# Kernel optimization log

Measured on AMD Instinct MI355X. Metric: run time of the kernel, lower is better.

## Reference

```python
"""One layer of a bidirectional hybrid encoder trunk with parallel head groups.

Inputs:
  x          (BATCH, SEQ, D_MODEL)  residual-stream input
  p          (DEPTH, BATCH, SEQ, 256) per-layer input embeddings
  parameters (see setup_inputs)
Output:
  (BATCH, SEQ, D_MODEL) final-RMSNormed residual stream.

Per layer: h_n = RMSNorm(h); one combined input projection -> column groups for
(A) 2-D neighbourhood attention heads (q,k,v,gate) and (B) bidirectional HGRN2
heads (q, forget_fwd, forget_bwd, input, gate). Each group output is head-wise
RMSNormed, multiplied by SiLU(gate), concatenated and sent through one output
projection; residual add; then a per-layer-embedding term gated by the residual
stream is added. One final RMSNorm.
"""
import jax, jax.numpy as jnp
from jax import lax
import numpy as np

D_MODEL = 1024
BATCH = 16
SEQ = 4096
DEPTH = 1

GRID_W = 64
MIX_WIDTH = D_MODEL
NA_WIDTH = MIX_WIDTH // 2
HG_WIDTH = MIX_WIDTH - NA_WIDTH
NA_HEADS = 8
NA_HEAD_DIM = NA_WIDTH // NA_HEADS
NA_ROWS = 8
NA_COLS = 16
NA_QCB = 16
NA_KCB = 2 * NA_QCB
HG_HEAD_DIM = 128
HG_HEADS = HG_WIDTH // HG_HEAD_DIM
HG_CHUNK = 64
PLE_DIM = 256
NORM_EPS = 1e-6
PROJ_WIDTHS = (NA_WIDTH, NA_WIDTH, NA_WIDTH, NA_WIDTH,
               HG_WIDTH, HG_WIDTH, HG_WIDTH, HG_WIDTH, HG_WIDTH)
PROJ_TOTAL = sum(PROJ_WIDTHS)


def rms_norm(x, g):
    xf = x.astype(jnp.float32)
    y = xf * lax.rsqrt(jnp.mean(xf * xf, axis=-1, keepdims=True) + NORM_EPS)
    return (y * g.astype(jnp.float32)).astype(x.dtype)


def group_rms_norm(x, g, n_heads):
    B, S, W = x.shape
    xh = x.reshape(B, S, n_heads, W // n_heads)
    gh = g.reshape(n_heads, W // n_heads)
    return rms_norm(xh, gh).reshape(B, S, W)


def neighborhood_attention(q, k, v, rpb):
    """2-D neighbourhood attention over the (ROWS, GRID_W) token grid.
    q, k, v: (B, S, NA_WIDTH); rpb: (NA_HEADS, 2*NA_ROWS-1, 2*NA_COLS-1).
    Each query attends to a clamped min(8,ROWS) x 16 window of keys."""
    B, S, _ = q.shape
    rows = S // GRID_W
    kh = min(NA_ROWS, rows)

    def to_grid(t):
        return t.reshape(B, rows, GRID_W, NA_HEADS, NA_HEAD_DIM).transpose(0, 3, 1, 2, 4)

    qg, kg, vg = to_grid(q), to_grid(k), to_grid(v)

    ncb = GRID_W // NA_QCB
    cols = np.arange(GRID_W)
    col_start = np.clip(cols - NA_COLS // 2, 0, GRID_W - NA_COLS)
    band_start = np.clip(np.arange(ncb) * NA_QCB - NA_COLS // 2, 0, GRID_W - NA_KCB)
    band_idx = band_start[:, None] + np.arange(NA_KCB)[None, :]
    qcol = cols.reshape(ncb, NA_QCB)[:, :, None]
    kcol = band_idx[:, None, :]
    cs = col_start.reshape(ncb, NA_QCB)[:, :, None]
    col_mask = (kcol >= cs) & (kcol < cs + NA_COLS)
    dc_idx = np.clip(kcol - qcol + NA_COLS - 1, 0, 2 * NA_COLS - 2)
    scale = NA_HEAD_DIM ** -0.5

    def row_block(r):
        rs = jnp.clip(r - kh // 2, 0, rows - kh)
        k_rows = lax.dynamic_slice_in_dim(kg, rs, kh, axis=2)
        v_rows = lax.dynamic_slice_in_dim(vg, rs, kh, axis=2)
        k_band = k_rows[:, :, :, band_idx, :]
        v_band = v_rows[:, :, :, band_idx, :]
        q_row = lax.dynamic_index_in_dim(qg, r, axis=2, keepdims=False)
        q_row = q_row.reshape(B, NA_HEADS, ncb, NA_QCB, NA_HEAD_DIM)
        s = jnp.einsum('bhnqd,bhinjd->bhnqij', q_row, k_band).astype(jnp.float32) * scale
        dr_idx = rs + jnp.arange(kh) - r + NA_ROWS - 1
        bias = rpb[:, dr_idx][:, :, dc_idx]
        bias = bias.transpose(0, 2, 3, 1, 4).astype(jnp.float32)
        s = jnp.where(col_mask[:, :, None, :], s + bias, -jnp.inf)
        shp = s.shape
        pr = jax.nn.softmax(s.reshape(shp[:-2] + (kh * NA_KCB,)), axis=-1).reshape(shp)
        o = jnp.einsum('bhnqij,bhinjd->bhnqd', pr.astype(v.dtype), v_band)
        return o.reshape(B, NA_HEADS, GRID_W, NA_HEAD_DIM)

    out = lax.map(row_block, jnp.arange(rows))
    return out.transpose(1, 0, 3, 2, 4).reshape(B, S, NA_WIDTH)


def _hgrn2_chunk_step(state, inp):
    qc, kc, vc, gc = inp
    C = qc.shape[2]
    b = jnp.cumsum(gc, axis=2)
    tri = jnp.tril(jnp.ones((C, C), dtype=bool))[:, :, None]
    inter = jnp.einsum('nhtk,nhkv->nhtv', qc * jnp.exp(b), state)
    diff = b[:, :, :, None, :] - b[:, :, None, :, :]
    decay = jnp.where(tri, jnp.exp(jnp.where(tri, diff, 0.0)), 0.0)
    scores = jnp.einsum('nhtk,nhsk,nhtsk->nhts', qc, kc, decay)
    intra = jnp.einsum('nhts,nhsv->nhtv', scores, vc)
    b_last = b[:, :, -1, :]
    new_state = jnp.exp(b_last)[..., None] * state + jnp.einsum(
        'nhsk,nhsv->nhkv', kc * jnp.exp(b_last[:, :, None, :] - b), vc)
    return new_state, inter + intra


def hgrn2_bidirectional(q_pre, f_pre_fwd, f_pre_bwd, i_in, lb):
    """HGRN2 with state expansion, one chunkwise scan per direction, summed.
    q_pre, f_pre_*, i_in: (B, S, HG_WIDTH); lb: (2, HG_WIDTH) lower bounds.
    Returns (B, S, HG_WIDTH) float32."""
    B, S, _ = q_pre.shape
    f32 = jnp.float32
    q = jax.nn.silu(q_pre.astype(f32))
    v = i_in.astype(f32)
    lbf = lb.astype(f32)[:, None, None, :]
    f = lbf + (1.0 - lbf) * jax.nn.sigmoid(jnp.stack([f_pre_fwd, f_pre_bwd]).astype(f32))
    logf = jnp.log(f)
    k = 1.0 - f
    qq = jnp.concatenate([q, jnp.flip(q, 1)], 0)
    kk = jnp.concatenate([k[0], jnp.flip(k[1], 1)], 0)
    vv = jnp.concatenate([v, jnp.flip(v, 1)], 0)
    gg = jnp.concatenate([logf[0], jnp.flip(logf[1], 1)], 0)
    nc = S // HG_CHUNK

    def chunks(t):
        t = t.reshape(2 * B, S, HG_HEADS, HG_HEAD_DIM).transpose(0, 2, 1, 3)
        return jnp.moveaxis(t.reshape(2 * B, HG_HEADS, nc, HG_CHUNK, HG_HEAD_DIM), 2, 0)

    state0 = jnp.zeros((2 * B, HG_HEADS, HG_HEAD_DIM, HG_HEAD_DIM), f32)
    _, o = lax.scan(_hgrn2_chunk_step, state0, (chunks(qq), chunks(kk), chunks(vv), chunks(gg)))
    o = jnp.moveaxis(o, 0, 2).reshape(2 * B, HG_HEADS, S, HG_HEAD_DIM)
    o = o[:B] + jnp.flip(o[B:], axis=2)
    return o.transpose(0, 2, 1, 3).reshape(B, S, HG_WIDTH)


def setup_inputs(seed: int = 0) -> dict:
    key = jax.random.key(seed)
    ks = jax.random.split(key, 13)
    f32 = jnp.float32
    x = jax.random.normal(ks[0], (BATCH, SEQ, D_MODEL), f32)
    p = jax.random.normal(ks[1], (DEPTH, BATCH, SEQ, PLE_DIM), f32)
    ln_mix = 1.0 + 0.02 * jax.random.normal(ks[2], (DEPTH, D_MODEL), f32)
    w_in = jax.random.normal(ks[3], (DEPTH, D_MODEL, PROJ_TOTAL), f32) * D_MODEL ** -0.5
    rpb = 0.1 * jax.random.normal(ks[4], (DEPTH, NA_HEADS, 2 * NA_ROWS - 1, 2 * NA_COLS - 1), f32)
    lb_logits = 0.5 * jax.random.normal(ks[5], (DEPTH + 1, 2, HG_WIDTH), f32)
    attn_norm = 1.0 + 0.02 * jax.random.normal(ks[6], (DEPTH, NA_WIDTH), f32)
    hgrn_norm = 1.0 + 0.02 * jax.random.normal(ks[7], (DEPTH, HG_WIDTH), f32)
    w_out = jax.random.normal(ks[8], (DEPTH, MIX_WIDTH, D_MODEL), f32) * MIX_WIDTH ** -0.5
    ln_ple = 1.0 + 0.02 * jax.random.normal(ks[9], (DEPTH, D_MODEL), f32)
    w_pg = jax.random.normal(ks[10], (DEPTH, D_MODEL, D_MODEL), f32) * D_MODEL ** -0.5
    w_pp = jax.random.normal(ks[11], (DEPTH, PLE_DIM, D_MODEL), f32) * PLE_DIM ** -0.5
    ln_final = 1.0 + 0.02 * jax.random.normal(ks[12], (D_MODEL,), f32)
    return {"x": x, "p": p, "ln_mix": ln_mix, "w_in": w_in, "rpb": rpb,
            "lb_logits": lb_logits, "attn_norm": attn_norm, "hgrn_norm": hgrn_norm,
            "w_out": w_out, "ln_ple": ln_ple, "w_pg": w_pg, "w_pp": w_pp,
            "ln_final": ln_final}


def reference(x, p, ln_mix, w_in, rpb, lb_logits, attn_norm, hgrn_norm, w_out,
              ln_ple, w_pg, w_pp, ln_final):
    lb_all = jnp.cumsum(jax.nn.softmax(lb_logits.astype(jnp.float32), axis=0), axis=0)
    split_at = list(np.cumsum(PROJ_WIDTHS)[:-1])
    h = x
    for layer in range(DEPTH):
        hn = rms_norm(h, ln_mix[layer])
        proj = hn @ w_in[layer]
        aq, ak, av, ag, hq, hf_f, hf_b, hi, hg = jnp.split(proj, split_at, axis=-1)
        a = neighborhood_attention(aq, ak, av, rpb[layer])
        a = group_rms_norm(a, attn_norm[layer], NA_HEADS) * jax.nn.silu(ag)
        r = hgrn2_bidirectional(hq, hf_f, hf_b, hi, lb_all[layer]).astype(h.dtype)
        r = group_rms_norm(r, hgrn_norm[layer], HG_HEADS) * jax.nn.silu(hg)
        h = h + jnp.concatenate([a, r], axis=-1) @ w_out[layer]
        gate = jax.nn.sigmoid(rms_norm(h, ln_ple[layer]) @ w_pg[layer])
        h = h + gate * (p[layer] @ w_pp[layer])
    return rms_norm(h, ln_final)
```

## Files before the change

kernel.hip:

```cpp
#include <hip/hip_runtime.h>
#include <hip/hip_cooperative_groups.h>
#include <cstdio>
namespace cg = cooperative_groups;

#ifndef N_LAUNCHES
#define N_LAUNCHES 1
#define PROBE_DUP -1
#endif

#define LAS __attribute__((address_space(3)))
typedef unsigned short bf16_t;
typedef short bf16x8 __attribute__((ext_vector_type(8)));
typedef float f32x2 __attribute__((ext_vector_type(2)));
typedef float f32x4 __attribute__((ext_vector_type(4)));
typedef float f32x16 __attribute__((ext_vector_type(16)));
typedef unsigned u32x2 __attribute__((ext_vector_type(2)));
typedef unsigned u32x4 __attribute__((ext_vector_type(4)));

constexpr int NTOK = 65536, DM = 1024, SEQ = 4096;
constexpr float EPS = 1e-6f;
constexpr size_t MiB = 1ull << 20;
constexpr size_t OFF_XB = 0, OFF_MIX = 0;
constexpr size_t OFF_Q = 128 * MiB, OFF_K = 192 * MiB, OFF_VT = 256 * MiB, OFF_SG = 320 * MiB, OFF_HQ = 384 * MiB;
constexpr size_t OFF_GF = 448 * MiB  , OFF_HIT = 576 * MiB, OFF_SHG = 640 * MiB;
// ... 160 lines not shown
            const char* a3 = a2 + kstep; const char* b3 = b2 + kstep;
            PG8_LDB(B0, 0, 0); PG8_SCHED; PG8_LDA(At, 0, 0); PG8_STAGE(PG8_SA(1, 1), a1 + hstep, voffA);
            PG8_WAIT_L(8); PG8_BAR; PG8_WAIT_L(0); PG8_MMA(0, 0, At, B0); PG8_BAR; PG8_SCHED;
            PG8_LDB(B1, 0, 1); PG8_STAGE(PG8_SB(0, 0), b2, voffB);
            PG8_BAR; PG8_WAIT_L(0); PG8_MMA(0, 1, At, B1); PG8_BAR;
            PG8_LDA(At, 0, 1); PG8_STAGE(PG8_SA(0, 0), a2, voffA);
            PG8_BAR; PG8_WAIT_L(0); PG8_MMA(1, 0, At, B0); PG8_BAR; PG8_SCHED;
            PG8_STAGE(PG8_SB(0, 1), b2 + hstep, voffB);
            PG8_WAIT_V(6); PG8_BAR; PG8_MMA(1, 1, At, B1); PG8_BAR;
            PG8_LDB(B0, 1, 0); PG8_SCHED; PG8_LDA(At, 1, 0); PG8_STAGE(PG8_SA(0, 1), a2 + hstep, voffA);
            PG8_WAIT_L(8); PG8_BAR; PG8_WAIT_L(0); PG8_MMA(0, 0, At, B0); PG8_BAR; PG8_SCHED;
            PG8_LDB(B1, 1, 1); PG8_STAGE(PG8_SB(1, 0), b3, voffB);
            PG8_BAR; PG8_WAIT_L(0); PG8_MMA(0, 1, At, B1); PG8_BAR;
            PG8_LDA(At, 1, 1); PG8_STAGE(PG8_SA(1, 0), a3, voffA);
            PG8_BAR; PG8_WAIT_L(0); PG8_MMA(1, 0, At, B0); PG8_BAR; PG8_SCHED;
            PG8_STAGE(PG8_SB(1, 1), b3 + hstep, voffB);
            PG8_WAIT_V(6); PG8_BAR; PG8_MMA(1, 1, At, B1); PG8_BAR;
        }
        E(acc, cur, wr, wc, fr, fq);
        if (!has_next) break;
#pragma unroll
        for (int a = 0; a < 2; ++a)
#pragma unroll
            for (int b = 0; b < 2; ++b)
#pragma unroll
                for (int m = 0; m < 4; ++m)
#pragma unroll
                    for (int n = 0; n < 2; ++n) acc[a][b][m][n] = (f32x4){0.f, 0.f, 0.f, 0.f};
        cur = nxt; cA = nA; cB = nB; ++ui;
    }
    PG8_WAIT_V(0);
    if (wr == 0) PG8_BAR;
    PG8_BAR;
#undef PG8_SA
#undef PG8_SB
#undef PG8_STAGE
#undef PG8_LDA
#undef PG8_LDB
#undef PG8_MMA
#undef PG8_WAIT_V
#undef PG8_WAIT_L
#undef PG8_BAR
#undef PG8_SCHED
}
struct PanelOrder {
    int panel, nN;
    __device__ bool next(int i, Unit& u) const { if (i >= nN) return false; u.pm = panel; u.pn = i; return true; }
};
}
using pg8::Unit;
typedef f32x4 AccT[2][2][4][2];

struct Epi1 {
    unsigned char* ws;
    static __device__ __forceinline__ bool swapped(const Unit& u) { const int grp = u.pn >> 1; return grp == 2 || grp == 7; }
    template <int GRP> __device__ __forceinline__ void run(const AccT& acc, const Unit& u, int wr, int wc, int fr, int fq) const {
        if constexpr (GRP == 2 || GRP == 7) {
            const int t00 = u.pm * 256 + wc * 32 + 8 * fq;
            const int b = t00 >> 12;
#pragma unroll
            for (int ai = 0; ai < 2; ++ai)
#pragma unroll
                for (int m = 0; m < 4; ++m) {
                    const int col = (u.pn & 1) * 256 + ai * 128 + wr * 64 + m * 16 + fr;
#pragma unroll
                    for (int bj = 0; bj < 2; ++bj) {
                        const int s = (t00 + bj * 128) & 4095;
                        float v[8];
#pragma unroll
                        for (int e = 0; e < 4; ++e) { v[e] = acc[ai][bj][m][0][e]; v[4 + e] = acc[ai][bj][m][1][e]; }
                        u32x4 w; w.x = pk2(v[0], v[1]); w.y = pk2(v[2], v[3]); w.z = pk2(v[4], v[5]); w.w = pk2(v[6], v[7]);
                        if constexpr (GRP == 2)
                            *(u32x4*)((bf16_t*)(ws + OFF_VT) + ((size_t)((b * 8 + (col >> 6)) * 64 + (s >> 6)) * 64 + (col & 63)) * 64 + (s & 63)) = w;
                        else
                            *(u32x4*)((bf16_t*)(ws + OFF_HIT) + ((size_t)(b * 512 + col)) * 4096 + s) = w;
                    }
                }
            return;
        }
        const int colg0 = (u.pn & 1) * 256 + wc * 32 + 8 * fq;
        const int row0 = u.pm * 256 + wr * 64 + fr;
        float lbv[16];
        if constexpr (GRP == 5 || GRP == 6) {
            const float* lb = (const float*)(ws + OFF_LB) + (GRP - 5) * 512 + colg0;
#pragma unroll
            for (int bj = 0; bj < 2; ++bj) {
                const f32x4 a = *(const f32x4*)(lb + bj * 128), b = *(const f32x4*)(lb + bj * 128 + 4);
#pragma unroll
                for (int e = 0; e < 4; ++e) { lbv[bj * 8 + e] = a[e]; lbv[bj * 8 + 4 + e] = b[e]; }
            }
        }
#pragma unroll
        for (int ai = 0; ai < 2; ++ai)
#pragma unroll
            for (int m = 0; m < 4; ++m) {
                const int row = row0 + ai * 128 + m * 16;
                const int b = row >> 12, s = row & 4095;
#pragma unroll
                for (int bj = 0; bj < 2; ++bj) {
                    const int col = colg0 + bj * 128;
                    float v[8];
#pragma unroll
                    for (int e = 0; e < 4; ++e) { v[e] = acc[ai][bj][m][0][e]; v[4 + e] = acc[ai][bj][m][1][e]; }
                    if constexpr (GRP == 7) {
                        bf16_t* base = (bf16_t*)(ws + OFF_HIT) + ((size_t)(b * 512 + col)) * 4096 + s;
#pragma unroll
                        for (int e = 0; e < 8; ++e) base[(size_t)e * 4096] = (bf16_t)(pk2(v[e], 0.f) & 0xffffu);
                    } else if constexpr (GRP == 2) {
                        bf16_t* base = (bf16_t*)(ws + OFF_VT) + ((size_t)((b * 8 + (col >> 6)) * 64 + (s >> 6)) * 64 + (col & 63)) * 64 + (s & 63);
#pragma unroll
                        for (int e = 0; e < 8; ++e) base[e * 64] = (bf16_t)(pk2(v[e], 0.f) & 0xffffu);
                    } else if constexpr (GRP <= 1) {
                        if constexpr (GRP == 0) {
#pragma unroll
                            for (int e = 0; e < 8; ++e) v[e] *= 0.18033688011112042f;
                        }
                        u32x4 w; w.x = pk2(v[0], v[1]); w.y = pk2(v[2], v[3]); w.z = pk2(v[4], v[5]); w.w = pk2(v[6], v[7]);
                        *(u32x4*)((bf16_t*)(ws + (GRP == 0 ? OFF_Q : OFF_K)) + ((size_t)(b * 8 + (col >> 6)) * 4096 + s) * 64 + (col & 63)) = w;
                    } else {
                        if constexpr (GRP == 3 || GRP == 8) {
                        } else if constexpr (GRP == 4) {
#pragma unroll
                            for (int e = 0; e < 8; ++e) v[e] = siluf_(v[e]);
                        } else {
#pragma unroll
                            for (int e = 0; e < 8; ++e) { const float l = lbv[bj * 8 + e]; v[e] = __builtin_amdgcn_logf(l + (1.0f - l) * sigmoidf_(v[e]));   }
                        }
                        constexpr size_t off = GRP == 3 ? OFF_SG : GRP == 4 ? OFF_HQ : GRP == 5 ? OFF_GF : GRP == 6 ? OFF_GF + 64 * MiB : OFF_SHG;
                        u32x4 w; w.x = pk2(v[0], v[1]); w.y = pk2(v[2], v[3]); w.z = pk2(v[4], v[5]); w.w = pk2(v[6], v[7]);
                        *(u32x4*)((bf16_t*)(ws + off) + (size_t)row * 512 + col) = w;
                    }
                }
            }
    }
// ... 145 lines not shown
    bf16_t* hfb; const bf16_t* pp; const bf16_t* hb; const LAS float* ss2l; LAS float* ss3l;
    __device__ __forceinline__ void operator()(const AccT& acc, const Unit& u, int wr, int wc, int fr, int fq) const {
        asm volatile("" : "+v"(fr), "+v"(fq));
        const int lrow0 = wr * 64 + fr, row0 = u.pm * 256 + lrow0, col0 = u.pn * 256 + wc * 32 + 8 * fq;
#pragma unroll
        for (int ai = 0; ai < 2; ++ai) {
            u32x4 hw[4][2], pw[4][2];
#pragma unroll
            for (int m = 0; m < 4; ++m)
#pragma unroll
                for (int bj = 0; bj < 2; ++bj) {
                    const size_t o = (size_t)(row0 + ai * 128 + m * 16) * 1024 + col0 + bj * 128;
                    hw[m][bj] = *(const u32x4*)(hb + o); pw[m][bj] = *(const u32x4*)(pp + o);
                }
#pragma unroll
            for (int m = 0; m < 4; ++m) {
                const int lrow = lrow0 + ai * 128 + m * 16, row = u.pm * 256 + lrow;
                const float rs = rsqrtf(ss2l[lrow] * (1.0f / 1024.0f) + EPS);
                float s2 = 0.f;
#pragma unroll
                for (int bj = 0; bj < 2; ++bj) {
                    const size_t o = (size_t)row * 1024 + col0 + bj * 128;
                    const u32x4 q = pw[m][bj], hq = hw[m][bj];
                    const float pv[8] = {bf_lo(q.x), bf_hi(q.x), bf_lo(q.y), bf_hi(q.y), bf_lo(q.z), bf_hi(q.z), bf_lo(q.w), bf_hi(q.w)};
                    const float hv[8] = {bf_lo(hq.x), bf_hi(hq.x), bf_lo(hq.y), bf_hi(hq.y), bf_lo(hq.z), bf_hi(hq.z), bf_lo(hq.w), bf_hi(hq.w)};
                    f32x4 r0, r1;
#pragma unroll
                    for (int e = 0; e < 4; ++e) {
                        r0[e] = hv[e] + sigmoidf_(acc[ai][bj][m][0][e] * rs) * pv[e];
                        r1[e] = hv[4 + e] + sigmoidf_(acc[ai][bj][m][1][e] * rs) * pv[4 + e];
                        s2 += r0[e] * r0[e] + r1[e] * r1[e];
                    }
                    u32x4 w; w.x = pk2(r0[0], r0[1]); w.y = pk2(r0[2], r0[3]); w.z = pk2(r1[0], r1[1]); w.w = pk2(r1[2], r1[3]);
                    *(u32x4*)(hfb + o) = w;
                }
                s2 += __shfl_xor(s2, 16); s2 += __shfl_xor(s2, 32);
                if (fq == 0) __hip_atomic_fetch_add(ss3l + lrow, s2, __ATOMIC_RELAXED, __HIP_MEMORY_SCOPE_WORKGROUP);
            }
        }
    }
};

__device__ __forceinline__ void transpose_w(const float* W, const float* scale, bf16_t* WT, int K, int N, int gt, int NT) {
    const int total = N * (K / 8);
    for (int idx = gt; idx < total; idx += NT) {
        const int n = idx % N, k0 = (idx / N) * 8;
        float v[8];
#pragma unroll
        for (int j = 0; j < 8; ++j) { v[j] = W[(size_t)(k0 + j) * N + n]; if (scale) v[j] *= scale[k0 + j]; }
        u32x4 w; w.x = pk2(v[0], v[1]); w.y = pk2(v[2], v[3]); w.z = pk2(v[4], v[5]); w.w = pk2(v[6], v[7]);
        *(u32x4*)(WT + (size_t)n * K + k0) = w;
    }
}
__device__ __forceinline__ void phase_prep(const Params& P) {
    const int tid = threadIdx.x, wave = tid >> 6, lane = tid & 63;
    const int gw = blockIdx.x * 8 + wave, NGW = gridDim.x * 8;
    const int gt = blockIdx.x * 512 + tid, NT = gridDim.x * 512;
    unsigned char* ws = P.ws;
    bf16_t* xb = (bf16_t*)(ws + OFF_XB);
    float* rstd1 = (float*)(ws + OFF_RSTD1);
    for (int row = gw; row < NTOK; row += 2 * NGW) {
        const int row2 = row + NGW;
        const f32x4* xr = (const f32x4*)(P.x + (size_t)row * 1024) + lane;
        const f32x4* xr2 = (const f32x4*)(P.x + (size_t)row2 * 1024) + lane;
        f32x4 v[4], v2[4]; float s = 0.f, s2 = 0.f;
#pragma unroll
        for (int j = 0; j < 4; ++j) { v[j] = xr[64 * j]; v2[j] = xr2[64 * j]; }
#pragma unroll
        for (int j = 0; j < 4; ++j) { s += v[j][0] * v[j][0] + v[j][1] * v[j][1] + v[j][2] * v[j][2] + v[j][3] * v[j][3];
                                      s2 += v2[j][0] * v2[j][0] + v2[j][1] * v2[j][1] + v2[j][2] * v2[j][2] + v2[j][3] * v2[j][3]; }
        s = wave_sum(s); s2 = wave_sum(s2);
        const float rs = rsqrtf(s * (1.0f / 1024.0f) + EPS), rs2 = rsqrtf(s2 * (1.0f / 1024.0f) + EPS);
        u32x2* o = (u32x2*)(xb + (size_t)row * 1024) + lane;
        u32x2* o2 = (u32x2*)(xb + (size_t)row2 * 1024) + lane;
#pragma unroll
        for (int j = 0; j < 4; ++j) { u32x2 w; w.x = pk2(v[j][0] * rs, v[j][1] * rs); w.y = pk2(v[j][2] * rs, v[j][3] * rs); o[64 * j] = w;
                                      u32x2 w2; w2.x = pk2(v2[j][0] * rs2, v2[j][1] * rs2); w2.y = pk2(v2[j][2] * rs2, v2[j][3] * rs2); o2[64 * j] = w2; }
    }
    bf16_t* pb = (bf16_t*)(ws + OFF_PB);
    for (int row = gw; row < NTOK; row += NGW) {
        const f32x4 v = ((const f32x4*)(P.p + (size_t)row * 256))[lane];
        u32x2 w; w.x = pk2(v[0], v[1]); w.y = pk2(v[2], v[3]);
        ((u32x2*)(pb + (size_t)row * 256))[lane] = w;
    }
    transpose_w(P.w_in, P.ln_mix, (bf16_t*)(ws + OFF_W1T), 1024, 4608, gt, NT);
    transpose_w(P.w_out, nullptr, (bf16_t*)(ws + OFF_W2T), 1024, 1024, gt, NT);
    transpose_w(P.w_pg, P.ln_ple, (bf16_t*)(ws + OFF_W3T), 1024, 1024, gt, NT);
    transpose_w(P.w_pp, nullptr, (bf16_t*)(ws + OFF_W4T), 256, 1024, gt, NT);
    float* lb = (float*)(ws + OFF_LB);
    for (int i = gt; i < 1024; i += NT) lb[i] = sigmoidf_(P.lb_logits[i] - P.lb_logits[1024 + i]);
    float* ss2 = (float*)(ws + OFF_SS2); float* ss3 = (float*)(ws + OFF_SS3);
    for (int i = gt; i < NTOK; i += NT) { ss2[i] = 0.f; ss3[i] = 0.f; }
}

constexpr int HS_LD = 136, HS_LD64 = 72;
constexpr int L_QT = 0, L_QH = 17408, L_KH = 34816, L_KT = 52224, L_VTT = 70656, L_P = 79872, L_ST = 89088, L_SEG = 106496, L_ETOT = 110592;
#define MFMA32(a, b, c) __builtin_amdgcn_mfma_f32_32x32x16_bf16((a), (b), (c), 0, 0, 0)
#define MFMA16(a, b, c) __builtin_amdgcn_mfma_f32_16x16x32_bf16((a), (b), (c), 0, 0, 0)

__device__ __forceinline__ void hgrn_scan_task(const Params& P, LAS unsigned char* lds, int task) {
    const int tid = threadIdx.x, w = __builtin_amdgcn_readfirstlane(tid >> 6), lane = tid & 63;
    const int half = task & 1, h = (task >> 1) & 3, b = (task >> 3) & 15, dir = task >> 7;
    LAS unsigned* QT32 = (LAS unsigned*)(lds + L_QT); LAS unsigned* QH32 = (LAS unsigned*)(lds + L_QH); LAS unsigned* KH32 = (LAS unsigned*)(lds + L_KH);
    LAS bf16_t* QT = (LAS bf16_t*)(lds + L_QT); LAS bf16_t* QH = (LAS bf16_t*)(lds + L_QH); LAS bf16_t* KH = (LAS bf16_t*)(lds + L_KH);
    LAS bf16_t* KT = (LAS bf16_t*)(lds + L_KT); LAS bf16_t* VTT = (LAS bf16_t*)(lds + L_VTT); LAS bf16_t* PL = (LAS bf16_t*)(lds + L_P);
    LAS bf16_t* ST = (LAS bf16_t*)(lds + L_ST); LAS float* SEG = (LAS float*)(lds + L_SEG); LAS float* ETOT = (LAS float*)(lds + L_ETOT);
    const bf16_t* G = (const bf16_t*)(P.ws + OFF_GF + (size_t)dir * 64 * MiB);
    const bf16_t* HQ = (const bf16_t*)(P.ws + OFF_HQ);
    const bf16_t* HIT = (const bf16_t*)(P.ws + OFF_HIT);
    bf16_t* OD = (bf16_t*)(P.ws + OFF_OD + (size_t)dir * 64 * MiB);
    for (int i = tid; i < 64 * HS_LD / 2; i += 512) ((LAS unsigned*)ST)[i] = 0u;
    f32x16 sacc;
#pragma unroll
    for (int i = 0; i < 16; ++i) sacc[i] = 0.f;
    const size_t tokbase = (size_t)b * 4096;
    const int r = lane & 31, hh = lane >> 5;
    const char* g_u = (const char*)G + (tokbase + 8 * w) * 1024 + h * 256;
    const char* q_u = (const char*)HQ + (tokbase + 8 * w) * 1024 + h * 256;
    const char* v_u = (const char*)HIT + ((size_t)((b * 4 + h) * 128 + half * 64)) * 8192;
    const unsigned gq_off = 4u * lane, v_off = (unsigned)(tid >> 3) * 8192u + (unsigned)(tid & 7) * 16u;
    unsigned gr[8], qr[8]; u32x4 vr;
#define HS_LOAD(c) do { const char* gc_ = g_u + (size_t)(c) * 65536; const char* qc_ = q_u + (size_t)(c) * 65536; \
        _Pragma("unroll") for (int i = 0; i < 8; ++i) { gr[i] = *(const unsigned*)(gc_ + i * 1024 + gq_off); qr[i] = *(const unsigned*)(qc_ + i * 1024 + gq_off); } \
        vr = *(const u32x4*)(v_u + (size_t)(c) * 128 + v_off); } while (0)
    { const int c0 = dir ? 63 : 0; HS_LOAD(c0); }
    for (int ci = 0; ci < 64; ++ci) {
        const int c = dir ? 63 - ci : ci;
        float g0[8], g1[8], bl0[8], bl1[8];
#pragma unroll
        for (int i = 0; i < 8; ++i) { g0[i] = bf_lo(gr[i]); g1[i] = bf_hi(gr[i]); }
        float a0 = 0.f, a1 = 0.f;
        if (dir == 0) {
#pragma unroll
            for (int i = 0; i < 8; ++i) { a0 += g0[i]; a1 += g1[i]; bl0[i] = a0; bl1[i] = a1; }
        } else {
#pragma unroll
            for (int i = 7; i >= 0; --i) { a0 += g0[i]; a1 += g1[i]; bl0[i] = a0; bl1[i] = a1; }
        }
        *(LAS f32x2*)(SEG + w * 128 + 2 * lane) = (f32x2){a0, a1};
        LDS_BAR();
        float off0 = 0.f, off1 = 0.f, ref0 = 0.f, ref1 = 0.f, tot0 = 0.f, tot1 = 0.f;
#pragma unroll
        for (int w2 = 0; w2 < 8; ++w2) {
            const f32x2 sv = *(const LAS f32x2*)(SEG + w2 * 128 + 2 * lane);
            tot0 += sv[0]; tot1 += sv[1];
// ... 214 lines not shown
                for (int q4 = 0; q4 < 4; ++q4) {
                    const f32x4 et = *(const LAS f32x4*)(ETOT + 32 * wb + 8 * q4 + 4 * hh);
#pragma unroll
                    for (int e = 0; e < 4; ++e) { sacc0[4 * q4 + e] *= et[e]; sacc1[4 * q4 + e] *= et[e]; }
                }
#pragma unroll
                for (int ks = 0; ks < 2; ++ks) {
                    const bf16x8 a = *(const LAS bf16x8*)(KT + (32 * wb + r) * S2_LDC + 16 * ks + 8 * hh);
                    sacc0 = MFMA32(a, *(const LAS bf16x8*)(VTT + r * S2_LDC + 16 * ks + 8 * hh), sacc0);
                    sacc1 = MFMA32(a, *(const LAS bf16x8*)(VTT + (32 + r) * S2_LDC + 16 * ks + 8 * hh), sacc1);
                }
#pragma unroll
                for (int q4 = 0; q4 < 4; ++q4) {
                    u32x2 w0, w1; w0.x = pk2(sacc0[4 * q4], sacc0[4 * q4 + 1]); w0.y = pk2(sacc0[4 * q4 + 2], sacc0[4 * q4 + 3]);
                    w1.x = pk2(sacc1[4 * q4], sacc1[4 * q4 + 1]); w1.y = pk2(sacc1[4 * q4 + 2], sacc1[4 * q4 + 3]);
                    *(LAS u32x2*)(ST + r * S2_LD + 32 * wb + 8 * q4 + 4 * hh) = w0;
                    *(LAS u32x2*)(ST + (32 + r) * S2_LD + 32 * wb + 8 * q4 + 4 * hh) = w1;
                }
            }
            LDS_BAR();
        }
    }
    LDS_BAR();
}

constexpr int AT_K = 0, AT_V = 61440, AT_RP = 122880 + 256;
__device__ __forceinline__ void phase_attn(const Params& P, LAS unsigned char* lds) {
    const int tid = threadIdx.x, wave = __builtin_amdgcn_readfirstlane(tid >> 6), lane = tid & 63;
    const int qi = lane & 15, g = lane >> 4;
    const bf16_t* Q = (const bf16_t*)(P.ws + OFF_Q); const bf16_t* Kp = (const bf16_t*)(P.ws + OFF_K);
    const bf16_t* VT = (const bf16_t*)(P.ws + OFF_VT); const bf16_t* SG = (const bf16_t*)(P.ws + OFF_SG);
    bf16_t* mix = (bf16_t*)(P.ws + OFF_MIX);
    LAS float* rpl = (LAS float*)(lds + AT_RP);
    const int jrow = 8 * (qi >> 2) + (qi & 3);
    u32x4 pk_[8], pv_[8];
#define AT_ISSUE(rnd_) do { const int h_ = (rnd_) & 7, n_ = ((rnd_) >> 3) & 3, rh_ = ((rnd_) >> 5) & 7, b_ = (rnd_) >> 8; \
        const int R0_ = min(max(8 * rh_ - 4, 0), 49), bs_ = min(max(16 * n_ - 8, 0), 32); \
        const bf16_t* kt_ = Kp + ((size_t)(b_ * 8 + h_) * 4096 + R0_ * 64 + bs_) * 64; \
        const bf16_t* vt_ = VT + ((size_t)(b_ * 8 + h_) * 64 + R0_) * 4096 + bs_; \
        _Pragma("unroll") for (int i = 0; i < 8; ++i) { const int q = tid + 512 * i; if (q < 3840) { \
            pk_[i] = *(const u32x4*)(kt_ + (q >> 8) * 4096 + ((q >> 3) & 31) * 64 + (q & 7) * 8); \
            pv_[i] = *(const u32x4*)(vt_ + (q >> 8) * 4096 + ((q >> 2) & 63) * 64 + (q & 3) * 8); } } } while (0)
    bf16x8 qn[2]; u32x2 gn[4];
#define AT_ISSUE_Q(rnd_) do { const int h_ = (rnd_) & 7, n_ = ((rnd_) >> 3) & 3, rr_ = (((rnd_) >> 5) & 7) * 8 + wave, b_ = (rnd_) >> 8; \
        const bf16_t* qq_ = Q + ((size_t)(b_ * 8 + h_) * 4096 + rr_ * 64 + 16 * n_) * 64 + qi * 64 + 8 * g; \
        const bf16_t* sg_ = SG + ((size_t)b_ * 4096 + rr_ * 64 + 16 * n_) * 512 + h_ * 64 + qi * 512 + 4 * g; \
        qn[0] = *(const bf16x8*)qq_; qn[1] = *(const bf16x8*)(qq_ + 32); \
        gn[0] = *(const u32x2*)sg_; gn[1] = *(const u32x2*)(sg_ + 16); gn[2] = *(const u32x2*)(sg_ + 32); gn[3] = *(const u32x2*)(sg_ + 48); } while (0)
    int rnd = blockIdx.x;
    if (rnd < 4096) { AT_ISSUE(rnd); AT_ISSUE_Q(rnd); }
    for (; rnd < 4096; rnd += gridDim.x) {
        const int h = rnd & 7, n = (rnd >> 3) & 3, rh = (rnd >> 5) & 7, b = rnd >> 8;
        const int R0 = min(max(8 * rh - 4, 0), 49), bs = min(max(16 * n - 8, 0), 32);
        LDS_BAR();
#pragma unroll
        for (int i = 0; i < 8; ++i) { const int q = tid + 512 * i; if (q < 3840) {
            const int col = (q >> 3) & 31, d = (q >> 2) & 63;
            *(LAS u32x4*)(lds + AT_K + ((q >> 8) * 32 + col) * 128 + (((q & 7) ^ (((col >> 1) & 1) | (((col >> 3) & 3) << 1))) * 16)) = pk_[i];
            *(LAS u32x4*)(lds + AT_V + ((q >> 8) * 64 + d) * 64 + (((q & 3) ^ ((d >> 2) & 3)) * 16)) = pv_[i]; } }
        if (tid < 465) rpl[tid] = P.rpb[h * 465 + tid] * 1.4426950408889634f;
        LDS_BAR();
        const bf16x8 qf[2] = {qn[0], qn[1]};
        const u32x2 gw2[4] = {gn[0], gn[1], gn[2], gn[3]};
        { const int nx = rnd + gridDim.x; if (nx < 4096) { AT_ISSUE(nx); AT_ISSUE_Q(nx); } }
        const int rr = 8 * rh + wave;
        const int rs = min(max(rr - 4, 0), 56), lrow0 = rs - R0;
        const int qc = 16 * n + qi, cs = min(max(qc - 8, 0), 48);
        bf16_t* mix_u = mix + ((size_t)b * 4096 + rr * 64 + 16 * n) * 1024 + h * 64;
        f32x4 sacc[16];
#pragma unroll
        for (int kb = 0; kb < 16; ++kb) {
            const int jc = jrow + 4 * (kb & 1);
            const LAS unsigned char* kr = lds + AT_K + ((lrow0 + (kb >> 1)) * 32 + jc) * 128;
            const int sw = ((jc >> 1) & 1) | (((jc >> 3) & 3) << 1);
            const bf16x8 k0 = *(const LAS bf16x8*)(kr + ((g ^ sw) * 16));
            const bf16x8 k1 = *(const LAS bf16x8*)(kr + (((4 + g) ^ sw) * 16));
            sacc[kb] = MFMA16(k0, qf[0], ((f32x4){0.f, 0.f, 0.f, 0.f}));
            sacc[kb] = MFMA16(k1, qf[1], sacc[kb]);
        }
        const LAS float* rp = rpl + (rs - rr + 7) * 31 + (bs + 8 * g - qc + 15);
        const int kc0 = bs + 8 * g;
        float mx = -INFINITY;
#pragma unroll
        for (int kb = 0; kb < 16; ++kb) {
#pragma unroll
            for (int j = 0; j < 4; ++j) {
                const int kc = kc0 + 4 * (kb & 1) + j;
                const bool valid = (kc >= cs) && (kc < cs + 16);
                float s = sacc[kb][j] + rp[(kb >> 1) * 31 + 4 * (kb & 1) + j];
                s = valid ? s : -INFINITY;
                sacc[kb][j] = s; mx = fmaxf(mx, s);
            }
        }
        mx = fmaxf(mx, __shfl_xor(mx, 16)); mx = fmaxf(mx, __shfl_xor(mx, 32));
        float sum = 0.f;
#pragma unroll
        for (int kb = 0; kb < 16; ++kb)
#pragma unroll
            for (int j = 0; j < 4; ++j) { const float pe = __builtin_amdgcn_exp2f(sacc[kb][j] - mx); sacc[kb][j] = pe; sum += pe; }
        sum += __shfl_xor(sum, 16); sum += __shfl_xor(sum, 32);
        f32x4 oacc[4];
#pragma unroll
        for (int db = 0; db < 4; ++db) oacc[db] = (f32x4){0.f, 0.f, 0.f, 0.f};
#pragma unroll
        for (int c = 0; c < 8; ++c) {
            u32x4 pw; pw.x = pk2(sacc[2 * c][0], sacc[2 * c][1]); pw.y = pk2(sacc[2 * c][2], sacc[2 * c][3]);
            pw.z = pk2(sacc[2 * c + 1][0], sacc[2 * c + 1][1]); pw.w = pk2(sacc[2 * c + 1][2], sacc[2 * c + 1][3]);
            const bf16x8 pf = __builtin_bit_cast(bf16x8, pw);
#pragma unroll
            for (int db = 0; db < 4; ++db) {
                const int d = db * 16 + qi;
                const bf16x8 vfr = *(const LAS bf16x8*)(lds + AT_V + ((lrow0 + c) * 64 + d) * 64 + ((g ^ ((d >> 2) & 3)) * 16));
                oacc[db] = MFMA16(vfr, pf, oacc[db]);
            }
// ... 14 lines not shown
            wv.x = pk2(oacc[db][0] * rn * an[0] * siluf_(bf_lo(gw2[db].x)), oacc[db][1] * rn * an[1] * siluf_(bf_hi(gw2[db].x)));
            wv.y = pk2(oacc[db][2] * rn * an[2] * siluf_(bf_lo(gw2[db].y)), oacc[db][3] * rn * an[3] * siluf_(bf_hi(gw2[db].y)));
            *(u32x2*)(mix_u + db * 16 + qi * 1024 + 4 * g) = wv;
        }
    }
    __syncthreads();
#undef AT_ISSUE
#undef AT_ISSUE_Q
}

__device__ __forceinline__ void phase_hpost(const Params& P) {
    const int tid = threadIdx.x, wave = tid >> 6, lane = tid & 63;
    const int gw = blockIdx.x * 8 + wave, NGW = gridDim.x * 8;
    const bf16_t* O0 = (const bf16_t*)(P.ws + OFF_OD); const bf16_t* O1 = (const bf16_t*)(P.ws + OFF_OD + 64 * MiB);
    const bf16_t* SHG = (const bf16_t*)(P.ws + OFF_SHG);
    bf16_t* mix = (bf16_t*)(P.ws + OFF_MIX);
    const int c0 = 8 * lane;
    const f32x4 n0 = *(const f32x4*)(P.hgrn_norm + c0), n1 = *(const f32x4*)(P.hgrn_norm + c0 + 4);
    const float nw[8] = {n0[0], n0[1], n0[2], n0[3], n1[0], n1[1], n1[2], n1[3]};
    for (int tok = gw; tok < NTOK; tok += NGW) {
        const u32x4 a = *(const u32x4*)(O0 + (size_t)tok * 512 + c0), bq = *(const u32x4*)(O1 + (size_t)tok * 512 + c0), gt = *(const u32x4*)(SHG + (size_t)tok * 512 + c0);
        float v[8] = {bf_lo(a.x) + bf_lo(bq.x), bf_hi(a.x) + bf_hi(bq.x), bf_lo(a.y) + bf_lo(bq.y), bf_hi(a.y) + bf_hi(bq.y),
                      bf_lo(a.z) + bf_lo(bq.z), bf_hi(a.z) + bf_hi(bq.z), bf_lo(a.w) + bf_lo(bq.w), bf_hi(a.w) + bf_hi(bq.w)};
        const float gv[8] = {bf_lo(gt.x), bf_hi(gt.x), bf_lo(gt.y), bf_hi(gt.y), bf_lo(gt.z), bf_hi(gt.z), bf_lo(gt.w), bf_hi(gt.w)};
        float s = 0.f;
#pragma unroll
        for (int e = 0; e < 8; ++e) s += v[e] * v[e];
        s += __shfl_xor(s, 1); s += __shfl_xor(s, 2); s += __shfl_xor(s, 4); s += __shfl_xor(s, 8);
        const float rn = rsqrtf(s * (1.0f / 128.0f) + EPS);
#pragma unroll
        for (int e = 0; e < 8; ++e) v[e] = v[e] * rn * nw[e] * gv[e];
        u32x4 wv; wv.x = pk2(v[0], v[1]); wv.y = pk2(v[2], v[3]); wv.z = pk2(v[4], v[5]); wv.w = pk2(v[6], v[7]);
        *(u32x4*)(mix + (size_t)tok * 1024 + 512 + c0) = wv;
    }
}

__device__ __forceinline__ void phase_final(const Params& P) {
    const int tid = threadIdx.x, wave = tid >> 6, lane = tid & 63;
    const int gw = blockIdx.x * 8 + wave, NGW = gridDim.x * 8;
    const float* ss3 = (const float*)(P.ws + OFF_SS3);
    f32x4 lw[4];
#pragma unroll
    for (int j = 0; j < 4; ++j) lw[j] = ((const f32x4*)P.ln_final)[lane + 64 * j];
    for (int row = gw; row < NTOK; row += NGW) {
        const float rs = rsqrtf(ss3[row] * (1.0f / 1024.0f) + EPS);
        f32x4* o = (f32x4*)(P.out + (size_t)row * 1024) + lane;
#pragma unroll
        for (int j = 0; j < 4; ++j) { f32x4 v = o[64 * j]; v = v * rs * lw[j]; o[64 * j] = v; }
    }
}

#define BLOCK_HANDOFF() do { __builtin_amdgcn_fence(__ATOMIC_RELEASE, "workgroup"); __syncthreads(); __builtin_amdgcn_fence(__ATOMIC_ACQUIRE, "workgroup"); } while (0)
__device__ __forceinline__ void phase_tail(const Params& P, LAS unsigned char* lds) {
    const int tid = threadIdx.x, wave = __builtin_amdgcn_readfirstlane(tid >> 6), lane = tid & 63;
    LAS float* ss2l = (LAS float*)(lds + 131072); LAS float* ss3l = ss2l + 256;
    const bf16_t* O0 = (const bf16_t*)(P.ws + OFF_OD); const bf16_t* O1 = (const bf16_t*)(P.ws + OFF_OD + 64 * MiB);
    const bf16_t* SHG = (const bf16_t*)(P.ws + OFF_SHG);
    bf16_t* mix = (bf16_t*)(P.ws + OFF_MIX);
    {
        const int panel = blockIdx.x;
        __syncthreads();
        ss2l[tid] = 0.f;
        const bool odd = (blockIdx.x & 1) != 0;
        if (odd) { __syncthreads();
        {
            pg8::PanelOrder S{panel, 4};
            pg8::Gemm g{(const bf16_t*)(P.ws + OFF_PB), (const bf16_t*)(P.ws + OFF_W4T), NTOK, 1024, 256};
            EpiPP E{(bf16_t*)(P.ws + OFF_PP)};
            pg8::gemm_phase(lds, g, S, E);
        }
        }
        {
            const int c0 = 8 * lane;
            const f32x4 n0 = *(const f32x4*)(P.hgrn_norm + c0), n1 = *(const f32x4*)(P.hgrn_norm + c0 + 4);
            const float nw[8] = {n0[0], n0[1], n0[2], n0[3], n1[0], n1[1], n1[2], n1[3]};
#pragma unroll 8
            for (int i = 0; i < 32; ++i) {
                const size_t tok = (size_t)panel * 256 + wave * 32 + i;
                const u32x4 a = *(const u32x4*)(O0 + tok * 512 + c0), bq = *(const u32x4*)(O1 + tok * 512 + c0), gt = *(const u32x4*)(SHG + tok * 512 + c0);
                float v[8] = {bf_lo(a.x) + bf_lo(bq.x), bf_hi(a.x) + bf_hi(bq.x), bf_lo(a.y) + bf_lo(bq.y), bf_hi(a.y) + bf_hi(bq.y),
                              bf_lo(a.z) + bf_lo(bq.z), bf_hi(a.z) + bf_hi(bq.z), bf_lo(a.w) + bf_lo(bq.w), bf_hi(a.w) + bf_hi(bq.w)};
                const float gv[8] = {bf_lo(gt.x), bf_hi(gt.x), bf_lo(gt.y), bf_hi(gt.y), bf_lo(gt.z), bf_hi(gt.z), bf_lo(gt.w), bf_hi(gt.w)};
                float s = 0.f;
#pragma unroll
                for (int e = 0; e < 8; ++e) s += v[e] * v[e];
                s += __shfl_xor(s, 1); s += __shfl_xor(s, 2); s += __shfl_xor(s, 4); s += __shfl_xor(s, 8);
                const float rn = rsqrtf(s * (1.0f / 128.0f) + EPS);
#pragma unroll
                for (int e = 0; e < 8; ++e) v[e] = v[e] * rn * nw[e] * siluf_(gv[e]);
                u32x4 wv; wv.x = pk2(v[0], v[1]); wv.y = pk2(v[2], v[3]); wv.z = pk2(v[4], v[5]); wv.w = pk2(v[6], v[7]);
                *(u32x4*)(mix + tok * 1024 + 512 + c0) = wv;
            }
        }
        BLOCK_HANDOFF();
        {
            pg8::PanelOrder S{panel, 4};
            pg8::Gemm g{(const bf16_t*)(P.ws + OFF_MIX), (const bf16_t*)(P.ws + OFF_W2T), NTOK, 1024, 1024};
            Epi2P E{P.x, P.out, (bf16_t*)(P.ws + OFF_HB), ss2l};
            pg8::gemm_phase(lds, g, S, E);
        }
        if (!odd) {
        {
            pg8::PanelOrder S{panel, 4};
            pg8::Gemm g{(const bf16_t*)(P.ws + OFF_PB), (const bf16_t*)(P.ws + OFF_W4T), NTOK, 1024, 256};
            EpiPP E{(bf16_t*)(P.ws + OFF_PP)};
            pg8::gemm_phase(lds, g, S, E);
        }
        }
        BLOCK_HANDOFF();
        {
            pg8::PanelOrder S{panel, 4};
            pg8::Gemm g{(const bf16_t*)(P.ws + OFF_HB), (const bf16_t*)(P.ws + OFF_W3T), NTOK, 1024, 1024};
            Epi3P E{(bf16_t*)(P.ws + OFF_HFB), (const bf16_t*)(P.ws + OFF_PP), (const bf16_t*)(P.ws + OFF_HB), ss2l, ss3l};
            pg8::gemm_phase(lds, g, S, E);
        }
        BLOCK_HANDOFF();
        {
            const bf16_t* hfb = (const bf16_t*)(P.ws + OFF_HFB);
            f32x4 lw[4];
#pragma unroll
            for (int j = 0; j < 2; ++j) { lw[2 * j] = *(const f32x4*)(P.ln_final + lane * 8 + 512 * j); lw[2 * j + 1] = *(const f32x4*)(P.ln_final + lane * 8 + 512 * j + 4); }
#pragma unroll 8
            for (int i = 0; i < 32; ++i) {
                const int lrow = wave * 32 + i;
                const float rs = rsqrtf(ss3l[lrow] * (1.0f / 1024.0f) + EPS);
                const size_t ro = ((size_t)panel * 256 + lrow) * 1024 + lane * 8;
                const u32x4 a = *(const u32x4*)(hfb + ro), bq = *(const u32x4*)(hfb + ro + 512);
                f32x4 v0 = {bf_lo(a.x), bf_hi(a.x), bf_lo(a.y), bf_hi(a.y)}, v1 = {bf_lo(a.z), bf_hi(a.z), bf_lo(a.w), bf_hi(a.w)};
                f32x4 v2 = {bf_lo(bq.x), bf_hi(bq.x), bf_lo(bq.y), bf_hi(bq.y)}, v3 = {bf_lo(bq.z), bf_hi(bq.z), bf_lo(bq.w), bf_hi(bq.w)};
                *(f32x4*)(P.out + ro) = v0 * rs * lw[0]; *(f32x4*)(P.out + ro + 4) = v1 * rs * lw[1];
                *(f32x4*)(P.out + ro + 512) = v2 * rs * lw[2]; *(f32x4*)(P.out + ro + 516) = v3 * rs * lw[3];
            }
        }
    }
}

template <int PH> __device__ __forceinline__ void run_phase(const Params& P, LAS unsigned char* lds) {
    if constexpr (PH == 0) {
        phase_prep(P);
    } else if constexpr (PH == 1) {
        pg8::StaticOrder S; S.init(NTOK, 4608, (int)gridDim.x, (int)blockIdx.x);
        pg8::Gemm g{(const bf16_t*)(P.ws + OFF_XB), (const bf16_t*)(P.ws + OFF_W1T), NTOK, 4608, 1024};
        Epi1 E{P.ws};
        pg8::gemm_phase(lds, g, S, E);
    } else if constexpr (PH == 2) {
#ifndef SKIP_SCAN
        for (int task = blockIdx.x; task < 256; task += gridDim.x) { if (task >> 7) hgrn_scan2<1>(P, lds, task); else hgrn_scan2<0>(P, lds, task); }
#if PROBE_DUP == 20
        for (int task = blockIdx.x; task < 256; task += gridDim.x) { if (task >> 7) hgrn_scan2<1>(P, lds, task); else hgrn_scan2<0>(P, lds, task); }
#endif
#else
        { u32x4* od = (u32x4*)(P.ws + OFF_OD); for (size_t i = (size_t)blockIdx.x * 512 + threadIdx.x; i < (128 * MiB) / 16; i += (size_t)gridDim.x * 512) od[i] = (u32x4){0u, 0u, 0u, 0u}; }
#endif
        phase_attn(P, lds);
#if PROBE_DUP == 21
        phase_attn(P, lds);
#endif
    } else if constexpr (PH == 3) {
        phase_hpost(P);
        __syncthreads();
        pg8::StaticOrder S; S.init(NTOK, 1024, (int)gridDim.x, (int)blockIdx.x);
        pg8::Gemm g{(const bf16_t*)(P.ws + OFF_PB), (const bf16_t*)(P.ws + OFF_W4T), NTOK, 1024, 256};
        EpiPP E{(bf16_t*)(P.ws + OFF_PP)};
        pg8::gemm_phase(lds, g, S, E);
    } else if constexpr (PH == 4) {
        pg8::StaticOrder S; S.init(NTOK, 1024, (int)gridDim.x, (int)blockIdx.x);
        pg8::Gemm g{(const bf16_t*)(P.ws + OFF_MIX), (const bf16_t*)(P.ws + OFF_W2T), NTOK, 1024, 1024};
        Epi2 E{P.x, P.out, (bf16_t*)(P.ws + OFF_HB), (float*)(P.ws + OFF_SS2)};
        pg8::gemm_phase(lds, g, S, E);
    } else if constexpr (PH == 5) {
        pg8::StaticOrder S; S.init(NTOK, 1024, (int)gridDim.x, (int)blockIdx.x);
        pg8::Gemm g{(const bf16_t*)(P.ws + OFF_HB), (const bf16_t*)(P.ws + OFF_W3T), NTOK, 1024, 1024};
        Epi3 E{P.out, (const bf16_t*)(P.ws + OFF_PP), (const float*)(P.ws + OFF_SS2), (float*)(P.ws + OFF_SS3)};
        pg8::gemm_phase(lds, g, S, E);
    } else {
        phase_final(P);
    }
}
#if N_LAUNCHES == 1
__global__ __launch_bounds__(512, 2) void fwd_kernel(Params P) {
    extern __shared__ __attribute__((aligned(16))) unsigned char shm[];
    LAS unsigned char* lds = (LAS unsigned char*)shm;
    cg::grid_group grid = cg::this_grid();
    volatile LAS unsigned* xst = (volatile LAS unsigned*)(lds + 131072 + 2048);
    if (threadIdx.x == 0) { xst[0] = 0u; xst[1] = 0u; }
    __syncthreads();
    const XcdBarrier xb = xcd_barrier_post((unsigned*)(P.ws + OFF_BAR), xst);
    run_phase<0>(P, lds); xcd_barrier(xb);
    run_phase<1>(P, lds); xcd_barrier(xb);
    run_phase<2>(P, lds); xcd_barrier(xb);
    phase_tail(P, lds);
    if (P.ws == nullptr) grid.sync();
}
#else
template <int PH> __global__ __launch_bounds__(512, 2) void k_ph(Params P) {
    extern __shared__ __attribute__((aligned(16))) unsigned char shm[];
    run_phase<PH>(P, (LAS unsigned char*)shm);
}
#endif

extern "C" void kernel_launch(void* const* d_in, const int* in_sizes, int n_in, void* d_out, int out_size, void* d_ws, size_t ws_size, hipStream_t stream) {
    static int grid = 0;
    if (grid == 0) {
        if (n_in != 13 || out_size != NTOK * DM || ws_size < WS_END) { fprintf(stderr, "kernel_launch: unexpected shapes (n_in %d out %d ws %zu)\n", n_in, out_size, ws_size); grid = -1; return; }
        int dev = 0, cus = 0;
        (void)hipGetDevice(&dev);
        (void)hipDeviceGetAttribute(&cus, hipDeviceAttributeMultiprocessorCount, dev);
        bool ok = true;
#if N_LAUNCHES == 1
        ok = ok && hipFuncSetAttribute((const void*)fwd_kernel, hipFuncAttributeMaxDynamicSharedMemorySize, LDS_BYTES) == hipSuccess;
        int per_cu = 0;
        (void)hipOccupancyMaxActiveBlocksPerMultiprocessor(&per_cu, (const void*)fwd_kernel, 512, LDS_BYTES);
        if (per_cu < 1) fprintf(stderr, "kernel_launch: occupancy query says %d blocks per CU\n", per_cu);
#else
        ok = ok && hipFuncSetAttribute((const void*)k_ph<0>, hipFuncAttributeMaxDynamicSharedMemorySize, LDS_BYTES) == hipSuccess;
        ok = ok && hipFuncSetAttribute((const void*)k_ph<1>, hipFuncAttributeMaxDynamicSharedMemorySize, LDS_BYTES) == hipSuccess;
        ok = ok && hipFuncSetAttribute((const void*)k_ph<2>, hipFuncAttributeMaxDynamicSharedMemorySize, LDS_BYTES) == hipSuccess;
        ok = ok && hipFuncSetAttribute((const void*)k_ph<3>, hipFuncAttributeMaxDynamicSharedMemorySize, LDS_BYTES) == hipSuccess;
        ok = ok && hipFuncSetAttribute((const void*)k_ph<4>, hipFuncAttributeMaxDynamicSharedMemorySize, LDS_BYTES) == hipSuccess;
        ok = ok && hipFuncSetAttribute((const void*)k_ph<5>, hipFuncAttributeMaxDynamicSharedMemorySize, LDS_BYTES) == hipSuccess;
        ok = ok && hipFuncSetAttribute((const void*)k_ph<6>, hipFuncAttributeMaxDynamicSharedMemorySize, LDS_BYTES) == hipSuccess;
#endif
        (void)hipGetLastError();
        if (!ok) { fprintf(stderr, "kernel_launch: hipFuncSetAttribute failed\n"); grid = -1; return; }
        grid = 256;
        if (cus < 256) { fprintf(stderr, "kernel_launch: needs 256 CUs (one 256-row panel per workgroup), device has %d\n", cus); grid = -1; return; }
    }
    if (grid < 0) return;
    Params P{};
    P.x = (const float*)d_in[0]; P.p = (const float*)d_in[1]; P.ln_mix = (const float*)d_in[2]; P.w_in = (const float*)d_in[3]; P.rpb = (const float*)d_in[4];
    P.lb_logits = (const float*)d_in[5]; P.attn_norm = (const float*)d_in[6]; P.hgrn_norm = (const float*)d_in[7]; P.w_out = (const float*)d_in[8];
    P.ln_ple = (const float*)d_in[9]; P.w_pg = (const float*)d_in[10]; P.w_pp = (const float*)d_in[11]; P.ln_final = (const float*)d_in[12];
    P.out = (float*)d_out; P.ws = (unsigned char*)d_ws;
#if N_LAUNCHES == 1
    if (hipMemsetAsync((char*)d_ws + OFF_BAR, 0, XCD_BAR_WORDS * sizeof(unsigned), stream) != hipSuccess) { fprintf(stderr, "kernel_launch: hipMemsetAsync of the barrier words failed\n"); return; }
    void* args[] = {&P};
    hipError_t e = hipLaunchCooperativeKernel((const void*)fwd_kernel, dim3(grid), dim3(512), args, LDS_BYTES, stream);
    if (e != hipSuccess) fprintf(stderr, "cooperative launch failed: %s (grid %d)\n", hipGetErrorString(e), grid);
#else
    hipLaunchKernelGGL(k_ph<0>, dim3(grid), dim3(512), LDS_BYTES, stream, P);
    hipLaunchKernelGGL(k_ph<1>, dim3(grid), dim3(512), LDS_BYTES, stream, P);
    hipLaunchKernelGGL(k_ph<2>, dim3(grid), dim3(512), LDS_BYTES, stream, P);
// ... 7 lines not shown
```

Baseline: 1.511 ms.

## Split input projection GEMM in halves and overlap second-half RMSNorm conversion

The prep phase now converts only the first half of the token rows to normalized bf16. The input projection GEMM is split into two half-size passes with a grid barrier between them. During the first pass, each block also converts a 128-row slice of the second half, odd blocks before their GEMM share and even blocks after it, so that conversion overlaps GEMM work on other blocks. The zeroing of the ss2/ss3 accumulators is removed from prep, and two LDS barriers in the attention phase become plain __syncthreads. This adds one grid barrier and a smaller GEMM per pass, which may worsen tile balance. The rows converted per block only cover the second half if the grid is exactly 256 blocks, and dropping the zeroing looks unsafe unless it happens elsewhere.

```diff
diff --git a/kernel.hip b/kernel.hip
--- a/kernel.hip
+++ b/kernel.hip
@@ -236,11 +236,11 @@
 typedef f32x4 AccT[2][2][4][2];
 
 struct Epi1 {
-    unsigned char* ws;
+    unsigned char* ws; int row_base;
     static __device__ __forceinline__ bool swapped(const Unit& u) { const int grp = u.pn >> 1; return grp == 2 || grp == 7; }
     template <int GRP> __device__ __forceinline__ void run(const AccT& acc, const Unit& u, int wr, int wc, int fr, int fq) const {
         if constexpr (GRP == 2 || GRP == 7) {
-            const int t00 = u.pm * 256 + wc * 32 + 8 * fq;
+            const int t00 = row_base + u.pm * 256 + wc * 32 + 8 * fq;
             const int b = t00 >> 12;
 #pragma unroll
             for (int ai = 0; ai < 2; ++ai)
@@ -263,7 +263,7 @@
             return;
         }
         const int colg0 = (u.pn & 1) * 256 + wc * 32 + 8 * fq;
-        const int row0 = u.pm * 256 + wr * 64 + fr;
+        const int row0 = row_base + u.pm * 256 + wr * 64 + fr;
         float lbv[16];
         if constexpr (GRP == 5 || GRP == 6) {
             const float* lb = (const float*)(ws + OFF_LB) + (GRP - 5) * 512 + colg0;
@@ -515,15 +515,10 @@
         *(u32x4*)(WT + (size_t)n * K + k0) = w;
     }
 }
-__device__ __forceinline__ void phase_prep(const Params& P) {
-    const int tid = threadIdx.x, wave = tid >> 6, lane = tid & 63;
-    const int gw = blockIdx.x * 8 + wave, NGW = gridDim.x * 8;
-    const int gt = blockIdx.x * 512 + tid, NT = gridDim.x * 512;
-    unsigned char* ws = P.ws;
-    bf16_t* xb = (bf16_t*)(ws + OFF_XB);
-    float* rstd1 = (float*)(ws + OFF_RSTD1);
-    for (int row = gw; row < NTOK; row += 2 * NGW) {
-        const int row2 = row + NGW;
+__device__ __forceinline__ void convert_x_rows(const Params& P, int r0, int n, int wv, int nw, int lane) {
+    bf16_t* xb = (bf16_t*)(P.ws + OFF_XB);
+    for (int row = r0 + wv; row < r0 + n; row += 2 * nw) {
+        const int row2 = row + nw;
         const f32x4* xr = (const f32x4*)(P.x + (size_t)row * 1024) + lane;
         const f32x4* xr2 = (const f32x4*)(P.x + (size_t)row2 * 1024) + lane;
         f32x4 v[4], v2[4]; float s = 0.f, s2 = 0.f;
@@ -540,6 +535,13 @@
         for (int j = 0; j < 4; ++j) { u32x2 w; w.x = pk2(v[j][0] * rs, v[j][1] * rs); w.y = pk2(v[j][2] * rs, v[j][3] * rs); o[64 * j] = w;
                                       u32x2 w2; w2.x = pk2(v2[j][0] * rs2, v2[j][1] * rs2); w2.y = pk2(v2[j][2] * rs2, v2[j][3] * rs2); o2[64 * j] = w2; }
     }
+}
+__device__ __forceinline__ void phase_prep(const Params& P) {
+    const int tid = threadIdx.x, wave = tid >> 6, lane = tid & 63;
+    const int gw = blockIdx.x * 8 + wave, NGW = gridDim.x * 8;
+    const int gt = blockIdx.x * 512 + tid, NT = gridDim.x * 512;
+    unsigned char* ws = P.ws;
+    convert_x_rows(P, 0, NTOK / 2, gw, NGW, lane);
     bf16_t* pb = (bf16_t*)(ws + OFF_PB);
     for (int row = gw; row < NTOK; row += NGW) {
         const f32x4 v = ((const f32x4*)(P.p + (size_t)row * 256))[lane];
@@ -552,8 +554,6 @@
     transpose_w(P.w_pp, nullptr, (bf16_t*)(ws + OFF_W4T), 256, 1024, gt, NT);
     float* lb = (float*)(ws + OFF_LB);
     for (int i = gt; i < 1024; i += NT) lb[i] = sigmoidf_(P.lb_logits[i] - P.lb_logits[1024 + i]);
-    float* ss2 = (float*)(ws + OFF_SS2); float* ss3 = (float*)(ws + OFF_SS3);
-    for (int i = gt; i < NTOK; i += NT) { ss2[i] = 0.f; ss3[i] = 0.f; }
 }
 
 constexpr int HS_LD = 136, HS_LD64 = 72;
@@ -874,14 +874,14 @@
     for (; rnd < 4096; rnd += gridDim.x) {
         const int h = rnd & 7, n = (rnd >> 3) & 3, rh = (rnd >> 5) & 7, b = rnd >> 8;
         const int R0 = min(max(8 * rh - 4, 0), 49), bs = min(max(16 * n - 8, 0), 32);
-        LDS_BAR();
+        __syncthreads();
 #pragma unroll
         for (int i = 0; i < 8; ++i) { const int q = tid + 512 * i; if (q < 3840) {
             const int col = (q >> 3) & 31, d = (q >> 2) & 63;
             *(LAS u32x4*)(lds + AT_K + ((q >> 8) * 32 + col) * 128 + (((q & 7) ^ (((col >> 1) & 1) | (((col >> 3) & 3) << 1))) * 16)) = pk_[i];
             *(LAS u32x4*)(lds + AT_V + ((q >> 8) * 64 + d) * 64 + (((q & 3) ^ ((d >> 2) & 3)) * 16)) = pv_[i]; } }
         if (tid < 465) rpl[tid] = P.rpb[h * 465 + tid] * 1.4426950408889634f;
-        LDS_BAR();
+        __syncthreads();
         const bf16x8 qf[2] = {qn[0], qn[1]};
         const u32x2 gw2[4] = {gn[0], gn[1], gn[2], gn[3]};
         { const int nx = rnd + gridDim.x; if (nx < 4096) { AT_ISSUE(nx); AT_ISSUE_Q(nx); } }
@@ -1002,7 +1002,8 @@
 
 #define BLOCK_HANDOFF() do { __builtin_amdgcn_fence(__ATOMIC_RELEASE, "workgroup"); __syncthreads(); __builtin_amdgcn_fence(__ATOMIC_ACQUIRE, "workgroup"); } while (0)
 __device__ __forceinline__ void phase_tail(const Params& P, LAS unsigned char* lds) {
-    const int tid = threadIdx.x, wave = __builtin_amdgcn_readfirstlane(tid >> 6), lane = tid & 63;
+    int tid_ = threadIdx.x; asm volatile("" : "+v"(tid_));
+    const int tid = tid_, wave = __builtin_amdgcn_readfirstlane(tid >> 6), lane = tid & 63;
     LAS float* ss2l = (LAS float*)(lds + 131072); LAS float* ss3l = ss2l + 256;
     const bf16_t* O0 = (const bf16_t*)(P.ws + OFF_OD); const bf16_t* O1 = (const bf16_t*)(P.ws + OFF_OD + 64 * MiB);
     const bf16_t* SHG = (const bf16_t*)(P.ws + OFF_SHG);
@@ -1091,7 +1092,7 @@
     } else if constexpr (PH == 1) {
         pg8::StaticOrder S; S.init(NTOK, 4608, (int)gridDim.x, (int)blockIdx.x);
         pg8::Gemm g{(const bf16_t*)(P.ws + OFF_XB), (const bf16_t*)(P.ws + OFF_W1T), NTOK, 4608, 1024};
-        Epi1 E{P.ws};
+        Epi1 E{P.ws, 0};
         pg8::gemm_phase(lds, g, S, E);
     } else if constexpr (PH == 2) {
 #ifndef SKIP_SCAN
@@ -1137,7 +1138,26 @@
     __syncthreads();
     const XcdBarrier xb = xcd_barrier_post((unsigned*)(P.ws + OFF_BAR), xst);
     run_phase<0>(P, lds); xcd_barrier(xb);
-    run_phase<1>(P, lds); xcd_barrier(xb);
+    {
+        const int wave_ = __builtin_amdgcn_readfirstlane((int)threadIdx.x >> 6), lane_ = (int)threadIdx.x & 63;
+        const bool odd_ = (blockIdx.x & 1) != 0;
+        if (odd_) convert_x_rows(P, NTOK / 2 + (int)blockIdx.x * 128, 128, wave_, 8, lane_);
+        {
+            pg8::StaticOrder S; S.init(NTOK / 2, 4608, (int)gridDim.x, (int)blockIdx.x);
+            pg8::Gemm g{(const bf16_t*)(P.ws + OFF_XB), (const bf16_t*)(P.ws + OFF_W1T), NTOK / 2, 4608, 1024};
+            Epi1 E{P.ws, 0};
+            pg8::gemm_phase(lds, g, S, E);
+        }
+        if (!odd_) convert_x_rows(P, NTOK / 2 + (int)blockIdx.x * 128, 128, wave_, 8, lane_);
+    }
+    xcd_barrier(xb);
+    {
+        pg8::StaticOrder S; S.init(NTOK / 2, 4608, (int)gridDim.x, (int)blockIdx.x);
+        pg8::Gemm g{(const bf16_t*)(P.ws + OFF_XB) + (size_t)(NTOK / 2) * 1024, (const bf16_t*)(P.ws + OFF_W1T), NTOK / 2, 4608, 1024};
+        Epi1 E{P.ws, NTOK / 2};
+        pg8::gemm_phase(lds, g, S, E);
+    }
+    xcd_barrier(xb);
     run_phase<2>(P, lds); xcd_barrier(xb);
     phase_tail(P, lds);
     if (P.ws == nullptr) grid.sync();
```

After: 1.494 ms. No clear change (-1.1%).
